# Performance work log

Measured on AMD Instinct MI355X. Metric: run time of the kernel, lower is better.

The kernel has to match this reference:

```python
import jax, jax.numpy as jnp
from jax import lax
import numpy as np

D_MODEL = 1024
BATCH = 16
SEQ = 2048
DEPTH = 1

CTX_LEN = 256
GRID_W = 64
RET_HEADS = 4
RET_DIM = 128
RET_WIDTH = RET_HEADS * RET_DIM
RET_CHUNK = 128
NA_HEADS = 8
NA_DIM = 64
NA_WIDTH = NA_HEADS * NA_DIM
NA_KH = 8
NA_KW = 16
MIX_WIDTH = RET_WIDTH + NA_WIDTH
IN_SPLITS = (RET_WIDTH, RET_WIDTH, RET_WIDTH, RET_WIDTH, NA_WIDTH, NA_WIDTH, NA_WIDTH)
IN_WIDTH = 4 * RET_WIDTH + 3 * NA_WIDTH
D_FF = 4 * D_MODEL
ROPE_BASE = 10000.0
NORM_EPS = 1e-6
N_MOD = 6
NEG_INF = -1e30


def rmsnorm(x, g):
    xf = x.astype(jnp.float32)
    y = xf * lax.rsqrt(jnp.mean(xf * xf, axis=-1, keepdims=True) + NORM_EPS)
    return (y * g.astype(jnp.float32)).astype(x.dtype)


def modulations(cvec, w_ada, b_ada):
    return jnp.split(jax.nn.silu(cvec) @ w_ada + b_ada, N_MOD, axis=-1)


def to_heads(t, n_heads):
    b, l, _ = t.shape
    return t.reshape(b, l, n_heads, -1).transpose(0, 2, 1, 3)


def axial_rope(x, pos_r, pos_c):
    d_axis = x.shape[-1] // 2
    n_freq = d_axis // 2
    inv = ROPE_BASE ** (-jnp.arange(n_freq, dtype=jnp.float32) / n_freq)

    def rot(seg, pos):
        ang = pos[:, None] * inv[None, :]
        cos, sin = jnp.cos(ang), jnp.sin(ang)
        s1 = seg[..., :n_freq].astype(jnp.float32)
        s2 = seg[..., n_freq:].astype(jnp.float32)
        return jnp.concatenate([s1 * cos - s2 * sin, s1 * sin + s2 * cos], axis=-1)

    out = jnp.concatenate([rot(x[..., :d_axis], pos_r), rot(x[..., d_axis:], pos_c)], axis=-1)
    return out.astype(x.dtype)


def retention_scan(q, k, v, log_gamma, state0, strict):
    b, h, l, dk = q.shape
    dv = v.shape[-1]
    nc = l // RET_CHUNK
    qc = (q * dk ** -0.5).reshape(b, h, nc, RET_CHUNK, dk)
    kc = k.reshape(b, h, nc, RET_CHUNK, dk)
    vc = v.reshape(b, h, nc, RET_CHUNK, dv)
    lg = log_gamma.astype(jnp.float32)[:, None]
    i = jnp.arange(RET_CHUNK, dtype=jnp.float32)
    diff = i[:, None] - i[None, :]
    mask = (diff > 0) if strict else (diff >= 0)
    decay = jnp.where(mask, jnp.exp(lg[:, :, None] * jnp.where(mask, diff, 0.0)), 0.0)
    scores = jnp.einsum('bhnid,bhnjd->bhnij', qc, kc) * decay[:, None]
    inner = jnp.einsum('bhnij,bhnje->bhnie', scores, vc)
    k_w = kc * jnp.exp(lg * (RET_CHUNK - 1.0 - i))[:, None, :, None]
    upd = jnp.einsum('bhnjd,bhnje->nbhde', k_w, vc).astype(jnp.float32)
    chunk_decay = jnp.exp(lg * RET_CHUNK)[:, :, None]

    def step(state, u):
        return chunk_decay * state + u, state

    state_final, state_prev = lax.scan(step, state0.astype(jnp.float32), upd)
    q_w = qc * jnp.exp(lg * (i + 1.0))[:, None, :, None]
    cross = jnp.einsum('bhnid,nbhde->bhnie', q_w, state_prev)
    out = (inner + cross).reshape(b, h, l, dv).astype(v.dtype)
    return out, state_final


def head_layernorm(o, w):
    of = o.astype(jnp.float32)
    mu = jnp.mean(of, axis=-1, keepdims=True)
    var = jnp.mean(jnp.square(of - mu), axis=-1, keepdims=True)
    y = (of - mu) * lax.rsqrt(var + NORM_EPS)
    b, h, l, dv = o.shape
    y = y.transpose(0, 2, 1, 3).reshape(b, l, h * dv)
    return (y * w.astype(jnp.float32)).astype(o.dtype)


def retention_mixer(q, k, v, g, qc, kc, vc, gc, log_gammas, gn_w, with_ctx_out):
    n = q.shape[1]
    tok = jnp.arange(n)
    pos_r = (tok // GRID_W).astype(jnp.float32)
    pos_c = (tok % GRID_W).astype(jnp.float32)
    q = axial_rope(to_heads(q, RET_HEADS), pos_r, pos_c)
    k = axial_rope(to_heads(k, RET_HEADS), pos_r, pos_c)
    v = to_heads(v, RET_HEADS)
    qc, kc, vc = to_heads(qc, RET_HEADS), to_heads(kc, RET_HEADS), to_heads(vc, RET_HEADS)
    b = q.shape[0]
    zero = jnp.zeros((b, RET_HEADS, RET_DIM, RET_DIM), jnp.float32)

    def flip(t):
        return jnp.flip(t, axis=2)

    ctx_f, s_f = retention_scan(qc, kc, vc, log_gammas[0], zero, False)
    lat_f, _ = retention_scan(q, k, v, log_gammas[0], s_f, False)
    ctx_b, s_b = retention_scan(flip(qc), flip(kc), flip(vc), log_gammas[1], zero, True)
    lat_b, _ = retention_scan(flip(q), flip(k), flip(v), log_gammas[1], s_b, True)
    lat = head_layernorm(lat_f + flip(lat_b), gn_w) * jax.nn.silu(g)
    ctx_out = None
    if with_ctx_out:
        ctx_out = head_layernorm(ctx_f + flip(ctx_b), gn_w) * jax.nn.silu(gc)
    return lat, ctx_out


def neighbourhood_attention(q, k, v, kc, vc, rpb):
    b, n, _ = q.shape
    rows = n // GRID_W
    kh = min(NA_KH, rows)

    def grid(t):
        return t.reshape(b, rows, GRID_W, NA_HEADS, NA_DIM).transpose(0, 3, 1, 2, 4)

    qg = grid(q) * NA_DIM ** -0.5
    kg, vg = grid(k), grid(v)
    kc, vc = to_heads(kc, NA_HEADS), to_heads(vc, NA_HEADS)
    r = jnp.arange(rows)
    row_idx = jnp.clip(r - kh // 2, 0, rows - kh)[:, None] + jnp.arange(kh)[None, :]
    nk = kh * GRID_W
    k_band = kg[:, :, row_idx].reshape(b, NA_HEADS, rows, nk, NA_DIM)
    v_band = vg[:, :, row_idx].reshape(b, NA_HEADS, rows, nk, NA_DIM)
    col = jnp.arange(GRID_W)
    col_start = jnp.clip(col - NA_KW // 2, 0, GRID_W - NA_KW)
    key_col = jnp.tile(col, kh)
    key_row = jnp.repeat(row_idx, GRID_W, axis=1)
    valid = (key_col[None, :] >= col_start[:, None]) & (key_col[None, :] < col_start[:, None] + NA_KW)
    dr = key_row - r[:, None] + (NA_KH - 1)
    dc = jnp.clip(key_col[None, :] - col[:, None] + (NA_KW - 1), 0, 2 * NA_KW - 2)
    bias = rpb[:, dr[:, None, :], dc[None, :, :]].astype(jnp.float32)
    bias = jnp.where(valid[None, None], bias, NEG_INF)
    s_loc = jnp.einsum('bhrqd,bhrkd->bhrqk', qg, k_band).astype(jnp.float32) + bias
    s_ctx = jnp.einsum('bhrqd,bhkd->bhrqk', qg, kc).astype(jnp.float32)
    p = jax.nn.softmax(jnp.concatenate([s_loc, s_ctx], axis=-1), axis=-1).astype(v.dtype)
    out = (jnp.einsum('bhrqk,bhrkd->bhrqd', p[..., :nk], v_band)
           + jnp.einsum('bhrqk,bhkd->bhrqd', p[..., nk:], vc))
    return out.transpose(0, 2, 3, 1, 4).reshape(b, n, NA_WIDTH)


def context_attention(qc, kc, vc):
    b, l, _ = qc.shape
    q, k, v = to_heads(qc, NA_HEADS), to_heads(kc, NA_HEADS), to_heads(vc, NA_HEADS)
    s = jnp.einsum('bhqd,bhkd->bhqk', q * NA_DIM ** -0.5, k).astype(jnp.float32)
    p = jax.nn.softmax(s, axis=-1).astype(v.dtype)
    o = jnp.einsum('bhqk,bhkd->bhqd', p, v)
    return o.transpose(0, 2, 1, 3).reshape(b, l, NA_WIDTH)


def squared_relu_mlp(h, w1, w2):
    return jnp.square(jax.nn.relu(h @ w1)) @ w2


def hybrid_layer(x, ctx, c, c_ctx, w_ada, b_ada, g_pre_mix, g_post_mix, g_pre_mlp, g_post_mlp,
                 w_in, ret_decay, ret_gn, na_rpb, w_out, w_mlp1, w_mlp2, update_ctx):
    sh1, sc1, gt1, sh2, sc2, gt2 = modulations(c[:, None, :], w_ada, b_ada)
    csh1, csc1, cgt1, csh2, csc2, cgt2 = modulations(c_ctx, w_ada, b_ada)
    split_at = [int(s) for s in np.cumsum(IN_SPLITS)[:-1]]
    h = rmsnorm(x, g_pre_mix) * (1.0 + sc1) + sh1
    hc = rmsnorm(ctx, g_pre_mix) * (1.0 + csc1) + csh1
    rq, rk, rv, rg, nq, nk, nv = jnp.split(h @ w_in, split_at, axis=-1)
    crq, crk, crv, crg, cnq, cnk, cnv = jnp.split(hc @ w_in, split_at, axis=-1)
    log_gammas = jax.nn.log_sigmoid(ret_decay.astype(jnp.float32))
    ret_lat, ret_ctx = retention_mixer(rq, rk, rv, rg, crq, crk, crv, crg, log_gammas, ret_gn, update_ctx)
    na_lat = neighbourhood_attention(nq, nk, nv, cnk, cnv, na_rpb)
    mix = jnp.concatenate([ret_lat, na_lat], axis=-1) @ w_out
    x = x + gt1 * rmsnorm(mix, g_post_mix)
    h2 = rmsnorm(x, g_pre_mlp) * (1.0 + sc2) + sh2
    x = x + gt2 * rmsnorm(squared_relu_mlp(h2, w_mlp1, w_mlp2), g_post_mlp)
    if update_ctx:
        na_ctx = context_attention(cnq, cnk, cnv)
        mix_c = jnp.concatenate([ret_ctx, na_ctx], axis=-1) @ w_out
        ctx = ctx + cgt1 * rmsnorm(mix_c, g_post_mix)
        hc2 = rmsnorm(ctx, g_pre_mlp) * (1.0 + csc2) + csh2
        ctx = ctx + cgt2 * rmsnorm(squared_relu_mlp(hc2, w_mlp1, w_mlp2), g_post_mlp)
    return x, ctx


def setup_inputs(seed: int = 0) -> dict:
    key = jax.random.key(seed)
    ks = jax.random.split(key, 17)

    def nrm(k, shape, s):
        return jax.random.normal(k, shape, jnp.float32) * s

    base_logit = jnp.log(2.0 ** (5.0 + jnp.arange(RET_HEADS, dtype=jnp.float32)) - 1.0)
    return {
        'x': nrm(ks[0], (BATCH, SEQ, D_MODEL), 1.0),
        'c': nrm(ks[1], (BATCH, D_MODEL), 1.0),
        'ctx': nrm(ks[2], (BATCH, CTX_LEN, D_MODEL), 1.0),
        'c_ctx': nrm(ks[3], (D_MODEL,), 1.0),
        'w_ada': nrm(ks[4], (DEPTH, D_MODEL, N_MOD * D_MODEL), D_MODEL ** -0.5),
        'b_ada': nrm(ks[5], (DEPTH, N_MOD * D_MODEL), 0.02),
        'g_pre_mix': 1.0 + nrm(ks[6], (DEPTH, D_MODEL), 0.02),
        'g_post_mix': 1.0 + nrm(ks[7], (DEPTH, D_MODEL), 0.02),
        'g_pre_mlp': 1.0 + nrm(ks[8], (DEPTH, D_MODEL), 0.02),
        'g_post_mlp': 1.0 + nrm(ks[9], (DEPTH, D_MODEL), 0.02),
        'w_in': nrm(ks[10], (DEPTH, D_MODEL, IN_WIDTH), D_MODEL ** -0.5),
        'ret_decay': base_logit[None, None, :] + nrm(ks[11], (DEPTH, 2, RET_HEADS), 0.1),
        'ret_gn': 1.0 + nrm(ks[12], (DEPTH, RET_WIDTH), 0.02),
        'na_rpb': nrm(ks[13], (DEPTH, NA_HEADS, 2 * NA_KH - 1, 2 * NA_KW - 1), 0.1),
        'w_out': nrm(ks[14], (DEPTH, MIX_WIDTH, D_MODEL), MIX_WIDTH ** -0.5),
        'w_mlp1': nrm(ks[15], (DEPTH, D_MODEL, D_FF), D_MODEL ** -0.5),
        'w_mlp2': nrm(ks[16], (DEPTH, D_FF, D_MODEL), D_FF ** -0.5),
    }


def reference(x, c, ctx, c_ctx, w_ada, b_ada, g_pre_mix, g_post_mix, g_pre_mlp, g_post_mlp,
              w_in, ret_decay, ret_gn, na_rpb, w_out, w_mlp1, w_mlp2):
    for layer in range(DEPTH):
        x, ctx = hybrid_layer(x, ctx, c, c_ctx, w_ada[layer], b_ada[layer], g_pre_mix[layer],
                              g_post_mix[layer], g_pre_mlp[layer], g_post_mlp[layer], w_in[layer],
                              ret_decay[layer], ret_gn[layer], na_rpb[layer], w_out[layer],
                              w_mlp1[layer], w_mlp2[layer], update_ctx=(layer + 1 < DEPTH))
    return x
```

## Files before the change

kernel.hip:

```cpp
#include <hip/hip_runtime.h>
#include <cstdint>
#include <cstdio>
#include <hip/hip_cooperative_groups.h>
namespace cg = cooperative_groups;

typedef unsigned short bf16_t;
typedef unsigned u32x4 __attribute__((ext_vector_type(4)));
typedef float f32x4 __attribute__((ext_vector_type(4)));

constexpr int D = 1024, NB = 16, SEQ = 2048, CTX = 256, ML = NB * SEQ, MC = NB * CTX, MT = ML + MC;
constexpr int INW = 3584, FF = 4096;
constexpr int C_RQ = 0, C_RK = 512, C_RV = 1024, C_RG = 1536, C_NQ = 2048, C_NK = 2560, C_NV = 3072;
constexpr float EPS = 1e-6f;
constexpr size_t MiB = 1u << 20;
constexpr size_t WS_MOD = 1 * MiB, WS_XN = 32 * MiB, WS_QKV = 104 * MiB, WS_HID = 104 * MiB, WS_MIX = 360 * MiB, WS_Y = 360 * MiB, WS_END = 488 * MiB;

__device__ __forceinline__ float bf2f(bf16_t v) { return __uint_as_float(((unsigned)v) << 16); }
__device__ __forceinline__ bf16_t f2bf(float f) { unsigned u = __float_as_uint(f); return (bf16_t)((u + 0x7fffu + ((u >> 16) & 1u)) >> 16); }
__device__ __forceinline__ float wave_sum(float v) {
#pragma unroll
    for (int o = 1; o < 64; o <<= 1) v += __shfl_xor(v, o);
    return v;
}
__device__ __forceinline__ float wave_max(float v) {
// ... 127 lines not shown
#undef PG8_LDA
#undef PG8_LDB
#undef PG8_MMA
#undef PG8_WAIT_V
#undef PG8_WAIT_L
#undef PG8_BAR
#undef PG8_SCHED
}
}


typedef short bf16x8_t __attribute__((ext_vector_type(8)));
typedef unsigned u32x2 __attribute__((ext_vector_type(2)));
#define MLAS __attribute__((address_space(3)))
#define MFMA16(a, b, c) __builtin_amdgcn_mfma_f32_16x16x32_bf16((a), (b), (c), 0, 0, 0)
constexpr size_t WS_RPF = 32 * MiB, WS_RPB = 424 * MiB, WS_ROPE = 1 * MiB + 512 * 1024;

__device__ __forceinline__ void rope_pair(u32x4& a, u32x4& b, const f32x4 c0, const f32x4 c1, const f32x4 s0, const f32x4 s1) {
    u32x4 oa, ob;
#pragma unroll
    for (int e = 0; e < 4; ++e) {
        const float x1l = __uint_as_float(a[e] << 16), x1h = __uint_as_float(a[e] & 0xffff0000u), x2l = __uint_as_float(b[e] << 16), x2h = __uint_as_float(b[e] & 0xffff0000u);
        const float cl = e < 2 ? c0[2 * e] : c1[2 * e - 4], ch = e < 2 ? c0[2 * e + 1] : c1[2 * e - 3], sl = e < 2 ? s0[2 * e] : s1[2 * e - 4], sh = e < 2 ? s0[2 * e + 1] : s1[2 * e - 3];
        oa[e] = pk2(x1l * cl - x2l * sl, x1h * ch - x2h * sh);
        ob[e] = pk2(x1l * sl + x2l * cl, x1h * sh + x2h * ch);
    }
    a = oa; b = ob;
}
__device__ __forceinline__ void ret_phase(MLAS unsigned char* lds, const bf16_t* __restrict__ QKV, const float* __restrict__ ret_decay, const float* __restrict__ ROPE, bf16_t* __restrict__ RPF, bf16_t* __restrict__ RPB, int G, int bx) {
    constexpr int RS = 272;
    constexpr int OFF_Q = 0, OFF_K = 128 * RS, OFF_KT = 2 * 128 * RS, OFF_VT = 3 * 128 * RS, OFF_ST = 3 * 128 * RS + 64 * RS;
    constexpr float QS = 0.08838834764831845f;
    const int tid = threadIdx.x, lane = tid & 63, w = __builtin_amdgcn_readfirstlane(tid >> 6), fr_ = lane & 15, fq_ = lane >> 4;
    for (int unit = bx; unit < 256; unit += G) {
        const int b = unit >> 4, h = (unit >> 2) & 3, dir = (unit >> 1) & 1, half = unit & 1, e0 = half * 64;
        const float lg2 = -log1pf(expf(-ret_decay[dir * 4 + h])) * 1.4426950408889634f;
        bf16_t* __restrict__ RP = dir ? RPB : RPF;
        const float cdec = exp2f(lg2 * 128.f);
        const int et = w & 3, dt0 = 4 * (w >> 2);
        const int i_ = 16 * w + fr_;
        float dbase[4], dstep[8];
#pragma unroll
        for (int jj = 0; jj < 4; ++jj) { const int x0 = dir ? 4 * fq_ + jj - i_ : i_ - 4 * fq_ - jj; dbase[jj] = exp2f(lg2 * (float)x0) * QS; }
#pragma unroll
        for (int nj = 0; nj < 8; ++nj) dstep[nj] = __uint_as_float(__builtin_amdgcn_readfirstlane(__float_as_uint(exp2f(lg2 * (dir ? 16.f : -16.f) * (float)nj))));
        const float csc = exp2f(lg2 * (dir ? (float)(128 - i_) : (float)(i_ + 1))) * QS;
        const int tok_ = tid & 127, dq = tid >> 7;
        const float ksc = exp2f(lg2 * (dir ? (float)tok_ : (float)(127 - tok_)));
        const float* ccp = ROPE + (tok_ & 63) * 32 + 8 * dq;
        const f32x4 cc0 = *(const f32x4*)(ccp), cc1 = *(const f32x4*)(ccp + 4), sc0 = *(const f32x4*)(ccp + 2048), sc1 = *(const f32x4*)(ccp + 2052);
        f32x4 st[4];
#pragma unroll
        for (int t = 0; t < 4; ++t) st[t] = (f32x4){0.f, 0.f, 0.f, 0.f};
        u32x4 pk4[4], pq4[4], pv2[2]; f32x4 pcr0, pcr1, psr0, psr1;
#define RET_ROWBASE(s_) ((s_) < 2 ? ML + b * CTX + 128 * (dir ? 1 - (s_) : (s_)) : b * SEQ + 128 * (dir ? 17 - (s_) : (s_) - 2))
#define RET_PREFETCH(s_) do { const int rb_ = RET_ROWBASE(s_); const bf16_t* rowp_ = QKV + (size_t)(rb_ + tok_) * INW; \
            _Pragma("unroll") for (int p = 0; p < 4; ++p) pk4[p] = *(const u32x4*)(rowp_ + C_RK + h * 128 + 8 * (dq + 4 * p)); \
            _Pragma("unroll") for (int p = 0; p < 2; ++p) pv2[p] = *(const u32x4*)(rowp_ + C_RV + h * 128 + e0 + 8 * (dq + 4 * p)); \
            if ((s_) >= 2) { _Pragma("unroll") for (int p = 0; p < 4; ++p) pq4[p] = *(const u32x4*)(rowp_ + C_RQ + h * 128 + 8 * (dq + 4 * p)); \
                const float* crp_ = ROPE + (((rb_ - b * SEQ) + tok_) >> 6) * 32 + 8 * dq; pcr0 = *(const f32x4*)(crp_); pcr1 = *(const f32x4*)(crp_ + 4); psr0 = *(const f32x4*)(crp_ + 2048); psr1 = *(const f32x4*)(crp_ + 2052); } } while (0)
        RET_PREFETCH(0);
        for (int s = 0; s < 18; ++s) {
            const bool isctx = s < 2;
            const int rowbase = RET_ROWBASE(s);
            int fr = fr_, fq = fq_, tok = tok_; asm volatile("" : "+v"(fr), "+v"(fq), "+v"(tok));
            __syncthreads();
            if (s > 0) {
#pragma unroll
                for (int t = 0; t < 4; ++t) { u32x2 pk; pk.x = pk2(st[t][0], st[t][1]); pk.y = pk2(st[t][2], st[t][3]);
                    *(MLAS u32x2*)(lds + OFF_ST + (16 * et + fr) * RS + (16 * (dt0 + t) + 4 * fq) * 2) = pk; }
            }
            if (!isctx) {
                rope_pair(pq4[0], pq4[1], pcr0, pcr1, psr0, psr1); rope_pair(pq4[2], pq4[3], cc0, cc1, sc0, sc1);
#pragma unroll
                for (int p = 0; p < 4; ++p) *(MLAS u32x4*)(lds + OFF_Q + tok * RS + (dq + 4 * p) * 16) = pq4[p];
                rope_pair(pk4[0], pk4[1], pcr0, pcr1, psr0, psr1); rope_pair(pk4[2], pk4[3], cc0, cc1, sc0, sc1);
#pragma unroll
                for (int p = 0; p < 4; ++p) *(MLAS u32x4*)(lds + OFF_K + tok * RS + (dq + 4 * p) * 16) = pk4[p];
            }
#pragma unroll
            for (int p = 0; p < 4; ++p) {
                const int dg = dq + 4 * p;
#pragma unroll
                for (int q = 0; q < 4; ++q) {
                    const unsigned wd = pk4[p][q];
                    const unsigned pr2 = pk2(__uint_as_float(wd << 16) * ksc, __uint_as_float(wd & 0xffff0000u) * ksc);
                    *(MLAS bf16_t*)(lds + OFF_KT + (8 * dg + 2 * q) * RS + tok * 2) = (bf16_t)(pr2 & 0xffffu);
                    *(MLAS bf16_t*)(lds + OFF_KT + (8 * dg + 2 * q + 1) * RS + tok * 2) = (bf16_t)(pr2 >> 16);
                }
            }
#pragma unroll
            for (int p = 0; p < 2; ++p) {
                const int dg = dq + 4 * p;
#pragma unroll
                for (int q = 0; q < 8; ++q) { const unsigned wd = pv2[p][q >> 1]; *(MLAS bf16_t*)(lds + OFF_VT + (8 * dg + q) * RS + tok * 2) = (bf16_t)((q & 1) ? (wd >> 16) : (wd & 0xffffu)); }
            }
            __builtin_amdgcn_sched_barrier(0);
            if (s + 1 < 18) RET_PREFETCH(s + 1);
            __syncthreads();
            if (!isctx) {
                const int i = 16 * w + fr;
                bf16x8_t aq[4];
#pragma unroll
                for (int ks = 0; ks < 4; ++ks) aq[ks] = *(const MLAS bf16x8_t*)(lds + OFF_Q + i * RS + (32 * ks + 8 * fq) * 2);
                f32x4 o[4];
#pragma unroll
                for (int ne = 0; ne < 4; ++ne) o[ne] = (f32x4){0.f, 0.f, 0.f, 0.f};
#pragma unroll
                for (int ne = 0; ne < 4; ++ne)
#pragma unroll
                    for (int ks = 0; ks < 4; ++ks) { const bf16x8_t bs = *(const MLAS bf16x8_t*)(lds + OFF_ST + (16 * ne + fr) * RS + (32 * ks + 8 * fq) * 2); o[ne] = MFMA16(bs, aq[ks], o[ne]); }
#pragma unroll
                for (int ne = 0; ne < 4; ++ne) o[ne] = o[ne] * csc;
                __builtin_amdgcn_sched_barrier(0);
                f32x4 sacc[8];
#pragma unroll
                for (int nj = 0; nj < 8; ++nj) { sacc[nj] = (f32x4){0.f, 0.f, 0.f, 0.f};
#pragma unroll
                    for (int ks = 0; ks < 4; ++ks) { const bf16x8_t kf = *(const MLAS bf16x8_t*)(lds + OFF_K + (16 * nj + fr) * RS + (32 * ks + 8 * fq) * 2); sacc[nj] = MFMA16(kf, aq[ks], sacc[nj]); } }
                __builtin_amdgcn_sched_barrier(0);
#pragma unroll
                for (int nj = 0; nj < 8; ++nj) {
                    float pv[4];
#pragma unroll
                    for (int jj = 0; jj < 4; ++jj) { const int j = 16 * nj + 4 * fq + jj; const bool ok = dir ? j > i : j <= i; pv[jj] = ok ? sacc[nj][jj] * dbase[jj] * dstep[nj] : 0.f; }
                    u32x2 pk; pk.x = pk2(pv[0], pv[1]); pk.y = pk2(pv[2], pv[3]);
                    *(MLAS u32x2*)(lds + OFF_Q + i * RS + (16 * nj + 4 * fq) * 2) = pk;
                }
                __builtin_amdgcn_sched_barrier(0);
#pragma unroll
                for (int ks = 0; ks < 4; ++ks) { const bf16x8_t bp = *(const MLAS bf16x8_t*)(lds + OFF_Q + i * RS + (32 * ks + 8 * fq) * 2);
#pragma unroll
                    for (int ne = 0; ne < 4; ++ne) { const bf16x8_t av = *(const MLAS bf16x8_t*)(lds + OFF_VT + (16 * ne + fr) * RS + (32 * ks + 8 * fq) * 2); o[ne] = MFMA16(av, bp, o[ne]); } }
#pragma unroll
                for (int ne = 0; ne < 4; ++ne) { u32x2 pk; pk.x = pk2(o[ne][0], o[ne][1]); pk.y = pk2(o[ne][2], o[ne][3]); *(u32x2*)(RP + (size_t)(rowbase + i) * 512 + h * 128 + e0 + 16 * ne + 4 * fq) = pk; }
            }
            __builtin_amdgcn_sched_barrier(0);
#pragma unroll
            for (int t = 0; t < 4; ++t) st[t] = st[t] * cdec;
#pragma unroll
            for (int ks = 0; ks < 4; ++ks) { const bf16x8_t bv = *(const MLAS bf16x8_t*)(lds + OFF_VT + (16 * et + fr) * RS + (32 * ks + 8 * fq) * 2);
#pragma unroll
                for (int t = 0; t < 4; ++t) { const bf16x8_t ak = *(const MLAS bf16x8_t*)(lds + OFF_KT + (16 * (dt0 + t) + fr) * RS + (32 * ks + 8 * fq) * 2); st[t] = MFMA16(ak, bv, st[t]); } }
        }
        __syncthreads();
#undef RET_ROWBASE
#undef RET_PREFETCH
    }
}
__device__ __forceinline__ void ret_combine(const bf16_t* __restrict__ RPF, const bf16_t* __restrict__ RPB, const bf16_t* __restrict__ QKV, const float* __restrict__ gn, bf16_t* __restrict__ MIX, int gw, int NGW, int lane) {
    const int col = (lane >> 4) * 128 + 8 * (lane & 15);
    f32x4 g0 = *(const f32x4*)(gn + col), g1 = *(const f32x4*)(gn + col + 4);
    for (int row = gw; row < ML; row += NGW) {
        const u32x4 av = *(const u32x4*)(RPF + (size_t)row * 512 + col), bv = *(const u32x4*)(RPB + (size_t)row * 512 + col);
        const u32x4 gv = *(const u32x4*)(QKV + (size_t)row * INW + C_RG + col);
        f32x4 v0, v1;
        v0.x = __uint_as_float(av.x << 16) + __uint_as_float(bv.x << 16); v0.y = __uint_as_float(av.x & 0xffff0000u) + __uint_as_float(bv.x & 0xffff0000u);
        v0.z = __uint_as_float(av.y << 16) + __uint_as_float(bv.y << 16); v0.w = __uint_as_float(av.y & 0xffff0000u) + __uint_as_float(bv.y & 0xffff0000u);
        v1.x = __uint_as_float(av.z << 16) + __uint_as_float(bv.z << 16); v1.y = __uint_as_float(av.z & 0xffff0000u) + __uint_as_float(bv.z & 0xffff0000u);
        v1.z = __uint_as_float(av.w << 16) + __uint_as_float(bv.w << 16); v1.w = __uint_as_float(av.w & 0xffff0000u) + __uint_as_float(bv.w & 0xffff0000u);
        float sm = (v0.x + v0.y) + (v0.z + v0.w) + (v1.x + v1.y) + (v1.z + v1.w);
#pragma unroll
        for (int o = 1; o < 16; o <<= 1) sm += __shfl_xor(sm, o);
        const float mean = sm * (1.f / 128.f);
        v0 = v0 - mean; v1 = v1 - mean;
        float sq = (v0.x * v0.x + v0.y * v0.y) + (v0.z * v0.z + v0.w * v0.w) + (v1.x * v1.x + v1.y * v1.y) + (v1.z * v1.z + v1.w * v1.w);
#pragma unroll
        for (int o = 1; o < 16; o <<= 1) sq += __shfl_xor(sq, o);
        const float rstd = rsqrtf(sq * (1.f / 128.f) + EPS);
        float y[8];
#pragma unroll
        for (int e = 0; e < 4; ++e) { y[e] = v0[e] * rstd * g0[e]; y[4 + e] = v1[e] * rstd * g1[e]; }
#pragma unroll
        for (int e = 0; e < 8; ++e) { const unsigned wd = gv[e >> 1]; const float g = (e & 1) ? __uint_as_float(wd & 0xffff0000u) : __uint_as_float(wd << 16); y[e] *= g / (1.f + __expf(-g)); }
        u32x4 ov; ov.x = pk2(y[0], y[1]); ov.y = pk2(y[2], y[3]); ov.z = pk2(y[4], y[5]); ov.w = pk2(y[6], y[7]);
        *(u32x4*)(MIX + (size_t)row * D + col) = ov;
    }
}


struct Na2Ctx { MLAS unsigned char* lds; int fr, fq, qrow, qcol, rs, cs, cb_lo; };
template <int PASS, int T0, int NT, int NDT, int VS, int OFF_K, int OFF_V, int RING>
__device__ __forceinline__ void na2_pass(const Na2Ctx& c, const int dt0, const bf16x8_t qf0, const bf16x8_t qf1, f32x4 (&o)[NDT], float& m, float& l, const unsigned (&baddr)[12]) {
    constexpr float SC = 0.125f * 1.4426950408889634f;
    const int fr = c.fr, fq = c.fq;
    __builtin_amdgcn_sched_barrier(0);
    f32x4 sa[NT];
#pragma unroll
    for (int t = 0; t < NT; ++t) {
        const int kidx = PASS == 0 ? 16 * t : ((c.rs + (T0 + t) / 3) % RING) * 64 + 16 * (c.cb_lo + (T0 + t) % 3);
        const MLAS unsigned char* kp = c.lds + OFF_K + (kidx + fr) * 144 + 16 * fq;
        const bf16x8_t k0 = *(const MLAS bf16x8_t*)(kp), k1 = *(const MLAS bf16x8_t*)(kp + 64);
// ... 285 lines not shown
#pragma unroll
                for (int u = 0; u < 16; ++u)
#pragma unroll
                    for (int r = 0; r < 17; ++r) acc[r] += sl[r * 1024 + k0 + u] * wv[u];
            }
#pragma unroll
            for (int r = 0; r < 17; ++r) red[(wave * 17 + r) * 64 + lane] = acc[r];
            __syncthreads();
            for (int e = tid; e < 17 * 64; e += NTHR) { const int r = e >> 6, cc = e & 63; float s = b_ada[bx * 64 + cc];
#pragma unroll
                for (int w = 0; w < 8; ++w) s += red[(w * 17 + r) * 64 + cc];
                MOD[r * 6144 + bx * 64 + cc] = s; }
            __syncthreads();
        }
        if (bx == G - 1) { float* ROPE = (float*)(ws + WS_ROPE);
            for (int e = tid; e < 64 * 32; e += NTHR) { const float inv = exp2f(-(float)(e & 31) * (13.287712379549449f / 32.f)); const float ang = (float)(e >> 5) * inv; ROPE[e] = cosf(ang); ROPE[2048 + e] = sinf(ang); } }
        LAS float* scr = (LAS float*)(lds + wave * 16384);
        constexpr int I_IN = (D / 64) * (INW / 32), I_O = (D / 64) * (D / 32), I_1 = (D / 64) * (FF / 32), I_2 = (FF / 64) * (D / 32);
        for (int it = gw; it < I_IN + I_O + I_1 + I_2; it += NGW) {
            int r = it;
            if (r < I_IN) { transpose_item(w_in, D, INW, WinT, scr, r, lane); continue; } r -= I_IN;
            if (r < I_O) { transpose_item(w_out, D, D, WoutT, scr, r, lane); continue; } r -= I_O;
            if (r < I_1) { transpose_item(w_mlp1, D, FF, W1T, scr, r, lane); continue; } r -= I_1;
            transpose_item(w_mlp2, FF, D, W2T, scr, r, lane);
        }
    }
    SEAM(0);
    if (IN(1)) {
        const int rpw = (MT + NGW - 1) / NGW, r0 = gw * rpw, r1 = min(MT, r0 + rpw);
        int curb = -1; f32x4 Bc[4], Cc[4], v[4], nv[4];
        if (r0 < r1) { const float* src = r0 < ML ? x + (size_t)r0 * D : ctx + (size_t)(r0 - ML) * D;
// ... 17 lines not shown
                u32x2 pk; pk.x = pk2(o.x, o.y); pk.y = pk2(o.z, o.w);
                *(u32x2*)(XN + (size_t)row * D + 256 * j + 4 * lane) = pk;
            }
#pragma unroll
            for (int j = 0; j < 4; ++j) v[j] = nv[j];
        }
    }
    SEAM(1);
    if (IN(2)) {
        pg8::Gemm g{XN, WinT, MT, INW, D}; pg8::StaticOrder S; S.init(MT, INW, G, bx);
        pg8::EpiBf16<0> E{QKV, INW};
        pg8::gemm_phase(lds, g, S, E);
    }
    SEAM(2);
    if (IN(4)) {
        ret_phase(lds, QKV, args.in[11], (const float*)(ws + WS_ROPE), (bf16_t*)(ws + WS_RPF), (bf16_t*)(ws + WS_RPB), G, vcu);
        __syncthreads();
        na2_phase(lds, QKV, args.in[13], MIX, out, out + (size_t)ML * 8 * 64, G, vcu);
    }
    if (IN(4) && IN(5)) GSYNC();
    if (IN(4)) ret_combine((const bf16_t*)(ws + WS_RPF), (const bf16_t*)(ws + WS_RPB), QKV, args.in[12], MIX, gw, NGW, lane);
    SEAM(4);
    if (IN(5)) {
        pg8::Gemm g{MIX, WoutT, ML, D, D}; pg8::StaticOrder S; S.init(ML, D, G, bx);
        pg8::EpiBf16<0> E{(bf16_t*)(ws + WS_RPB), D};
        pg8::gemm_phase(lds, g, S, E);
    }
    SEAM(5);
    if (IN(6)) {
        const bf16_t* T = (const bf16_t*)(ws + WS_RPB);
        {
        bf16_t* H2w = H2;
        const int rpw = (ML + NGW - 1) / NGW, r0 = gw * rpw, r1 = min(ML, r0 + rpw);
        int curb = -1; f32x4 Ac[4], Bc[4], Cc[4], xv[4], nx[4]; u32x2 tv[4], nt[4];
        if (r0 < r1) {
#pragma unroll
// ... 105 lines not shown
```

Measured before the change: 1.284 ms.

## Parallelize retention scan across chunks with per-chunk state updates and prefix scan

Replaces the sequential per-(batch,head,dir) retention loop over 18 chunks with three phases. First, a chunk-parallel pass computes per-chunk K^T·V state updates for both directions. Then a grid-wide scan accumulates decayed states, and a final chunk-parallel pass does the intra-chunk attention plus cross-chunk contribution, fusing the group-norm and swish gating that used to live in a separate combine pass. This exposes far more parallel units than the original 256 serial ones and removes the intermediate forward/backward partial-output buffers. The cost is an extra grid sync and extra global traffic for the per-chunk states.

```diff
diff --git a/kernel.hip b/kernel.hip
--- a/kernel.hip
+++ b/kernel.hip
@@ -165,6 +165,8 @@
 typedef unsigned u32x2 __attribute__((ext_vector_type(2)));
 #define MLAS __attribute__((address_space(3)))
 #define MFMA16(a, b, c) __builtin_amdgcn_mfma_f32_16x16x32_bf16((a), (b), (c), 0, 0, 0)
+constexpr int NTHR_ = 512;
+constexpr size_t WS_UF = 32 * MiB, WS_UB = 424 * MiB;
 constexpr size_t WS_RPF = 32 * MiB, WS_RPB = 424 * MiB, WS_ROPE = 1 * MiB + 512 * 1024;
 
 __device__ __forceinline__ void rope_pair(u32x4& a, u32x4& b, const f32x4 c0, const f32x4 c1, const f32x4 s0, const f32x4 s1) {
@@ -178,155 +180,193 @@
     }
     a = oa; b = ob;
 }
-__device__ __forceinline__ void ret_phase(MLAS unsigned char* lds, const bf16_t* __restrict__ QKV, const float* __restrict__ ret_decay, const float* __restrict__ ROPE, bf16_t* __restrict__ RPF, bf16_t* __restrict__ RPB, int G, int bx) {
-    constexpr int RS = 272;
-    constexpr int OFF_Q = 0, OFF_K = 128 * RS, OFF_KT = 2 * 128 * RS, OFF_VT = 3 * 128 * RS, OFF_ST = 3 * 128 * RS + 64 * RS;
+
+__device__ __forceinline__ void retu_phase(MLAS unsigned char* lds, const bf16_t* __restrict__ QKV, const float* __restrict__ ret_decay, const float* __restrict__ ROPE, bf16_t* __restrict__ UF, bf16_t* __restrict__ UB, int G, int bx) {
+    constexpr int RS = 272, OFF_KT = 0, OFF_VF = 128 * RS, OFF_VB = 2 * 128 * RS;
+    const int tid = threadIdx.x, lane = tid & 63, w = __builtin_amdgcn_readfirstlane(tid >> 6), fr_ = lane & 15, fq_ = lane >> 4;
+    const int tok_ = tid & 127, dq = tid >> 7;
+    const float* ccp = ROPE + (tok_ & 63) * 32 + 8 * dq;
+    const f32x4 cc0 = *(const f32x4*)(ccp), cc1 = *(const f32x4*)(ccp + 4), sc0 = *(const f32x4*)(ccp + 2048), sc1 = *(const f32x4*)(ccp + 2052);
+#pragma nounroll
+    for (int unit = bx; unit < 64 * 18; unit += G) {
+        const int bh = unit / 18, c = unit % 18, b = bh >> 2, h = bh & 3;
+        const bool isctx = c < 2;
+        const int rowbase = isctx ? ML + b * CTX + 128 * c : b * SEQ + 128 * (c - 2);
+        const float lgf2 = ROPE[4096 + (h * 2) * 16], lgb2 = ROPE[4096 + (h * 2 + 1) * 16];
+        int fr = fr_, fq = fq_, tok = tok_; asm volatile("" : "+v"(fr), "+v"(fq), "+v"(tok));
+        const float ksf = __builtin_amdgcn_exp2f(lgf2 * (float)(127 - tok)), ksb = __builtin_amdgcn_exp2f(lgb2 * (float)tok);
+        const bf16_t* rowp = QKV + (size_t)(rowbase + tok) * INW;
+        u32x4 pk4[4], pv4[4];
+#pragma unroll
+        for (int p = 0; p < 4; ++p) { pk4[p] = *(const u32x4*)(rowp + C_RK + h * 128 + 8 * (dq + 4 * p)); pv4[p] = *(const u32x4*)(rowp + C_RV + h * 128 + 8 * (dq + 4 * p)); }
+        if (!isctx) {
+            const float* crp = ROPE + (((rowbase - b * SEQ) + tok) >> 6) * 32 + 8 * dq;
+            const f32x4 cr0 = *(const f32x4*)(crp), cr1 = *(const f32x4*)(crp + 4), sr0 = *(const f32x4*)(crp + 2048), sr1 = *(const f32x4*)(crp + 2052);
+            rope_pair(pk4[0], pk4[1], cr0, cr1, sr0, sr1); rope_pair(pk4[2], pk4[3], cc0, cc1, sc0, sc1);
+        }
+        __syncthreads();
+#pragma unroll
+        for (int p = 0; p < 4; ++p) {
+            const int dg = dq + 4 * p;
+#pragma unroll
+            for (int q = 0; q < 8; ++q) { const unsigned wd = pk4[p][q >> 1]; *(MLAS bf16_t*)(lds + OFF_KT + (8 * dg + q) * RS + tok * 2) = (bf16_t)((q & 1) ? (wd >> 16) : (wd & 0xffffu)); }
+#pragma unroll
+            for (int q = 0; q < 4; ++q) {
+                const unsigned wd = pv4[p][q]; const float vl = __uint_as_float(wd << 16), vh = __uint_as_float(wd & 0xffff0000u);
+                const unsigned pf = pk2(vl * ksf, vh * ksf), pb = pk2(vl * ksb, vh * ksb);
+                *(MLAS bf16_t*)(lds + OFF_VF + (8 * dg + 2 * q) * RS + tok * 2) = (bf16_t)(pf & 0xffffu); *(MLAS bf16_t*)(lds + OFF_VF + (8 * dg + 2 * q + 1) * RS + tok * 2) = (bf16_t)(pf >> 16);
+                *(MLAS bf16_t*)(lds + OFF_VB + (8 * dg + 2 * q) * RS + tok * 2) = (bf16_t)(pb & 0xffffu); *(MLAS bf16_t*)(lds + OFF_VB + (8 * dg + 2 * q + 1) * RS + tok * 2) = (bf16_t)(pb >> 16);
+            }
+        }
+        __syncthreads();
+        bf16x8_t bvf[4], bvb[4];
+#pragma unroll
+        for (int ks = 0; ks < 4; ++ks) { bvf[ks] = *(const MLAS bf16x8_t*)(lds + OFF_VF + (16 * w + fr) * RS + (32 * ks + 8 * fq) * 2); bvb[ks] = *(const MLAS bf16x8_t*)(lds + OFF_VB + (16 * w + fr) * RS + (32 * ks + 8 * fq) * 2); }
+        const int sf = isctx ? c : c, sb = isctx ? 1 - c : 19 - c;
+        bf16_t* uf = UF + ((size_t)(bh * 18 + sf) * 128 + 16 * w + fr) * 128 + 4 * fq;
+        bf16_t* ub = UB + ((size_t)(bh * 18 + sb) * 128 + 16 * w + fr) * 128 + 4 * fq;
+#pragma unroll
+        for (int dt = 0; dt < 8; ++dt) {
+            f32x4 af = (f32x4){0.f, 0.f, 0.f, 0.f}, ab = (f32x4){0.f, 0.f, 0.f, 0.f};
+#pragma unroll
+            for (int ks = 0; ks < 4; ++ks) { const bf16x8_t ak = *(const MLAS bf16x8_t*)(lds + OFF_KT + (16 * dt + fr) * RS + (32 * ks + 8 * fq) * 2); af = MFMA16(ak, bvf[ks], af); ab = MFMA16(ak, bvb[ks], ab); }
+            u32x2 pf, pb; pf.x = pk2(af[0], af[1]); pf.y = pk2(af[2], af[3]); pb.x = pk2(ab[0], ab[1]); pb.y = pk2(ab[2], ab[3]);
+            *(u32x2*)(uf + 16 * dt) = pf; *(u32x2*)(ub + 16 * dt) = pb;
+        }
+    }
+    __syncthreads();
+}
+__device__ __forceinline__ void rets_phase(const float* __restrict__ RETC, bf16_t* __restrict__ UF, bf16_t* __restrict__ UB, int G, int bx) {
+    const int nthr = G * NTHR_;
+    for (int task = bx * NTHR_ + (int)threadIdx.x; task < 128 * 2048; task += nthr) {
+        const int bd = task >> 11, g8 = task & 2047, bh = bd >> 1, dir = bd & 1, h = bh & 3;
+        const float cdec = RETC[(h * 2 + dir) * 16 + 9];
+        bf16_t* base = (dir ? UB : UF) + (size_t)bh * 18 * 16384 + g8 * 8;
+        float st[8];
+#pragma unroll
+        for (int e = 0; e < 8; ++e) st[e] = 0.f;
+#pragma unroll
+        for (int bt = 0; bt < 2; ++bt) {
+            u32x4 u[9];
+#pragma unroll
+            for (int k = 0; k < 9; ++k) u[k] = *(const u32x4*)(base + (size_t)(9 * bt + k) * 16384);
+#pragma unroll
+            for (int k = 0; k < 9; ++k) {
+                if (9 * bt + k >= 2) { u32x4 o; o.x = pk2(st[0], st[1]); o.y = pk2(st[2], st[3]); o.z = pk2(st[4], st[5]); o.w = pk2(st[6], st[7]);
+                    *(u32x4*)(base + (size_t)(9 * bt + k) * 16384) = o; }
+#pragma unroll
+                for (int e = 0; e < 4; ++e) { st[2 * e] = st[2 * e] * cdec + __uint_as_float(u[k][e] << 16); st[2 * e + 1] = st[2 * e + 1] * cdec + __uint_as_float(u[k][e] & 0xffff0000u); }
+            }
+        }
+    }
+}
+__device__ __forceinline__ void reto_phase(MLAS unsigned char* lds, const bf16_t* __restrict__ QKV, const float* __restrict__ ret_decay, const float* __restrict__ ROPE, const float* __restrict__ gn,
+                                           const bf16_t* __restrict__ UF, const bf16_t* __restrict__ UB, bf16_t* __restrict__ MIX, int G, int bx) {
+    constexpr int RS = 272, OFF_Q = 0, OFF_K = 128 * RS, OFF_VT = 2 * 128 * RS, OFF_ST = 3 * 128 * RS;
     constexpr float QS = 0.08838834764831845f;
     const int tid = threadIdx.x, lane = tid & 63, w = __builtin_amdgcn_readfirstlane(tid >> 6), fr_ = lane & 15, fq_ = lane >> 4;
-    for (int unit = bx; unit < 256; unit += G) {
-        const int b = unit >> 4, h = (unit >> 2) & 3, dir = (unit >> 1) & 1, half = unit & 1, e0 = half * 64;
-        const float lg2 = -log1pf(expf(-ret_decay[dir * 4 + h])) * 1.4426950408889634f;
-        bf16_t* __restrict__ RP = dir ? RPB : RPF;
-        const float cdec = exp2f(lg2 * 128.f);
-        const int et = w & 3, dt0 = 4 * (w >> 2);
-        const int i_ = 16 * w + fr_;
-        float dbase[4], dstep[8];
-#pragma unroll
-        for (int jj = 0; jj < 4; ++jj) { const int x0 = dir ? 4 * fq_ + jj - i_ : i_ - 4 * fq_ - jj; dbase[jj] = exp2f(lg2 * (float)x0) * QS; }
-#pragma unroll
-        for (int nj = 0; nj < 8; ++nj) dstep[nj] = __uint_as_float(__builtin_amdgcn_readfirstlane(__float_as_uint(exp2f(lg2 * (dir ? 16.f : -16.f) * (float)nj))));
-        const float csc = exp2f(lg2 * (dir ? (float)(128 - i_) : (float)(i_ + 1))) * QS;
-        const int tok_ = tid & 127, dq = tid >> 7;
-        const float ksc = exp2f(lg2 * (dir ? (float)tok_ : (float)(127 - tok_)));
-        const float* ccp = ROPE + (tok_ & 63) * 32 + 8 * dq;
-        const f32x4 cc0 = *(const f32x4*)(ccp), cc1 = *(const f32x4*)(ccp + 4), sc0 = *(const f32x4*)(ccp + 2048), sc1 = *(const f32x4*)(ccp + 2052);
-        f32x4 st[4];
-#pragma unroll
-        for (int t = 0; t < 4; ++t) st[t] = (f32x4){0.f, 0.f, 0.f, 0.f};
-        u32x4 pk4[4], pq4[4], pv2[2]; f32x4 pcr0, pcr1, psr0, psr1;
-#define RET_ROWBASE(s_) ((s_) < 2 ? ML + b * CTX + 128 * (dir ? 1 - (s_) : (s_)) : b * SEQ + 128 * (dir ? 17 - (s_) : (s_) - 2))
-#define RET_PREFETCH(s_) do { const int rb_ = RET_ROWBASE(s_); const bf16_t* rowp_ = QKV + (size_t)(rb_ + tok_) * INW; \
-            _Pragma("unroll") for (int p = 0; p < 4; ++p) pk4[p] = *(const u32x4*)(rowp_ + C_RK + h * 128 + 8 * (dq + 4 * p)); \
-            _Pragma("unroll") for (int p = 0; p < 2; ++p) pv2[p] = *(const u32x4*)(rowp_ + C_RV + h * 128 + e0 + 8 * (dq + 4 * p)); \
-            if ((s_) >= 2) { _Pragma("unroll") for (int p = 0; p < 4; ++p) pq4[p] = *(const u32x4*)(rowp_ + C_RQ + h * 128 + 8 * (dq + 4 * p)); \
-                const float* crp_ = ROPE + (((rb_ - b * SEQ) + tok_) >> 6) * 32 + 8 * dq; pcr0 = *(const f32x4*)(crp_); pcr1 = *(const f32x4*)(crp_ + 4); psr0 = *(const f32x4*)(crp_ + 2048); psr1 = *(const f32x4*)(crp_ + 2052); } } while (0)
-        RET_PREFETCH(0);
-        for (int s = 0; s < 18; ++s) {
-            const bool isctx = s < 2;
-            const int rowbase = RET_ROWBASE(s);
-            int fr = fr_, fq = fq_, tok = tok_; asm volatile("" : "+v"(fr), "+v"(fq), "+v"(tok));
-            __syncthreads();
-            if (s > 0) {
-#pragma unroll
-                for (int t = 0; t < 4; ++t) { u32x2 pk; pk.x = pk2(st[t][0], st[t][1]); pk.y = pk2(st[t][2], st[t][3]);
-                    *(MLAS u32x2*)(lds + OFF_ST + (16 * et + fr) * RS + (16 * (dt0 + t) + 4 * fq) * 2) = pk; }
-            }
-            if (!isctx) {
-                rope_pair(pq4[0], pq4[1], pcr0, pcr1, psr0, psr1); rope_pair(pq4[2], pq4[3], cc0, cc1, sc0, sc1);
-#pragma unroll
-                for (int p = 0; p < 4; ++p) *(MLAS u32x4*)(lds + OFF_Q + tok * RS + (dq + 4 * p) * 16) = pq4[p];
-                rope_pair(pk4[0], pk4[1], pcr0, pcr1, psr0, psr1); rope_pair(pk4[2], pk4[3], cc0, cc1, sc0, sc1);
-#pragma unroll
-                for (int p = 0; p < 4; ++p) *(MLAS u32x4*)(lds + OFF_K + tok * RS + (dq + 4 * p) * 16) = pk4[p];
-            }
-#pragma unroll
-            for (int p = 0; p < 4; ++p) {
-                const int dg = dq + 4 * p;
-#pragma unroll
-                for (int q = 0; q < 4; ++q) {
-                    const unsigned wd = pk4[p][q];
-                    const unsigned pr2 = pk2(__uint_as_float(wd << 16) * ksc, __uint_as_float(wd & 0xffff0000u) * ksc);
-                    *(MLAS bf16_t*)(lds + OFF_KT + (8 * dg + 2 * q) * RS + tok * 2) = (bf16_t)(pr2 & 0xffffu);
-                    *(MLAS bf16_t*)(lds + OFF_KT + (8 * dg + 2 * q + 1) * RS + tok * 2) = (bf16_t)(pr2 >> 16);
-                }
-            }
-#pragma unroll
-            for (int p = 0; p < 2; ++p) {
-                const int dg = dq + 4 * p;
-#pragma unroll
-                for (int q = 0; q < 8; ++q) { const unsigned wd = pv2[p][q >> 1]; *(MLAS bf16_t*)(lds + OFF_VT + (8 * dg + q) * RS + tok * 2) = (bf16_t)((q & 1) ? (wd >> 16) : (wd & 0xffffu)); }
-            }
-            __builtin_amdgcn_sched_barrier(0);
-            if (s + 1 < 18) RET_PREFETCH(s + 1);
-            __syncthreads();
-            if (!isctx) {
-                const int i = 16 * w + fr;
-                bf16x8_t aq[4];
-#pragma unroll
-                for (int ks = 0; ks < 4; ++ks) aq[ks] = *(const MLAS bf16x8_t*)(lds + OFF_Q + i * RS + (32 * ks + 8 * fq) * 2);
-                f32x4 o[4];
-#pragma unroll
-                for (int ne = 0; ne < 4; ++ne) o[ne] = (f32x4){0.f, 0.f, 0.f, 0.f};
-#pragma unroll
-                for (int ne = 0; ne < 4; ++ne)
-#pragma unroll
-                    for (int ks = 0; ks < 4; ++ks) { const bf16x8_t bs = *(const MLAS bf16x8_t*)(lds + OFF_ST + (16 * ne + fr) * RS + (32 * ks + 8 * fq) * 2); o[ne] = MFMA16(bs, aq[ks], o[ne]); }
-#pragma unroll
-                for (int ne = 0; ne < 4; ++ne) o[ne] = o[ne] * csc;
-                __builtin_amdgcn_sched_barrier(0);
-                f32x4 sacc[8];
-#pragma unroll
-                for (int nj = 0; nj < 8; ++nj) { sacc[nj] = (f32x4){0.f, 0.f, 0.f, 0.f};
-#pragma unroll
-                    for (int ks = 0; ks < 4; ++ks) { const bf16x8_t kf = *(const MLAS bf16x8_t*)(lds + OFF_K + (16 * nj + fr) * RS + (32 * ks + 8 * fq) * 2); sacc[nj] = MFMA16(kf, aq[ks], sacc[nj]); } }
-                __builtin_amdgcn_sched_barrier(0);
-#pragma unroll
-                for (int nj = 0; nj < 8; ++nj) {
-                    float pv[4];
-#pragma unroll
-                    for (int jj = 0; jj < 4; ++jj) { const int j = 16 * nj + 4 * fq + jj; const bool ok = dir ? j > i : j <= i; pv[jj] = ok ? sacc[nj][jj] * dbase[jj] * dstep[nj] : 0.f; }
-                    u32x2 pk; pk.x = pk2(pv[0], pv[1]); pk.y = pk2(pv[2], pv[3]);
-                    *(MLAS u32x2*)(lds + OFF_Q + i * RS + (16 * nj + 4 * fq) * 2) = pk;
-                }
-                __builtin_amdgcn_sched_barrier(0);
-#pragma unroll
-                for (int ks = 0; ks < 4; ++ks) { const bf16x8_t bp = *(const MLAS bf16x8_t*)(lds + OFF_Q + i * RS + (32 * ks + 8 * fq) * 2);
-#pragma unroll
-                    for (int ne = 0; ne < 4; ++ne) { const bf16x8_t av = *(const MLAS bf16x8_t*)(lds + OFF_VT + (16 * ne + fr) * RS + (32 * ks + 8 * fq) * 2); o[ne] = MFMA16(av, bp, o[ne]); } }
-#pragma unroll
-                for (int ne = 0; ne < 4; ++ne) { u32x2 pk; pk.x = pk2(o[ne][0], o[ne][1]); pk.y = pk2(o[ne][2], o[ne][3]); *(u32x2*)(RP + (size_t)(rowbase + i) * 512 + h * 128 + e0 + 16 * ne + 4 * fq) = pk; }
-            }
-            __builtin_amdgcn_sched_barrier(0);
-#pragma unroll
-            for (int t = 0; t < 4; ++t) st[t] = st[t] * cdec;
-#pragma unroll
-            for (int ks = 0; ks < 4; ++ks) { const bf16x8_t bv = *(const MLAS bf16x8_t*)(lds + OFF_VT + (16 * et + fr) * RS + (32 * ks + 8 * fq) * 2);
-#pragma unroll
-                for (int t = 0; t < 4; ++t) { const bf16x8_t ak = *(const MLAS bf16x8_t*)(lds + OFF_KT + (16 * (dt0 + t) + fr) * RS + (32 * ks + 8 * fq) * 2); st[t] = MFMA16(ak, bv, st[t]); } }
-        }
-        __syncthreads();
-#undef RET_ROWBASE
-#undef RET_PREFETCH
-    }
-}
-__device__ __forceinline__ void ret_combine(const bf16_t* __restrict__ RPF, const bf16_t* __restrict__ RPB, const bf16_t* __restrict__ QKV, const float* __restrict__ gn, bf16_t* __restrict__ MIX, int gw, int NGW, int lane) {
-    const int col = (lane >> 4) * 128 + 8 * (lane & 15);
-    f32x4 g0 = *(const f32x4*)(gn + col), g1 = *(const f32x4*)(gn + col + 4);
-    for (int row = gw; row < ML; row += NGW) {
-        const u32x4 av = *(const u32x4*)(RPF + (size_t)row * 512 + col), bv = *(const u32x4*)(RPB + (size_t)row * 512 + col);
-        const u32x4 gv = *(const u32x4*)(QKV + (size_t)row * INW + C_RG + col);
-        f32x4 v0, v1;
-        v0.x = __uint_as_float(av.x << 16) + __uint_as_float(bv.x << 16); v0.y = __uint_as_float(av.x & 0xffff0000u) + __uint_as_float(bv.x & 0xffff0000u);
-        v0.z = __uint_as_float(av.y << 16) + __uint_as_float(bv.y << 16); v0.w = __uint_as_float(av.y & 0xffff0000u) + __uint_as_float(bv.y & 0xffff0000u);
-        v1.x = __uint_as_float(av.z << 16) + __uint_as_float(bv.z << 16); v1.y = __uint_as_float(av.z & 0xffff0000u) + __uint_as_float(bv.z & 0xffff0000u);
-        v1.z = __uint_as_float(av.w << 16) + __uint_as_float(bv.w << 16); v1.w = __uint_as_float(av.w & 0xffff0000u) + __uint_as_float(bv.w & 0xffff0000u);
-        float sm = (v0.x + v0.y) + (v0.z + v0.w) + (v1.x + v1.y) + (v1.z + v1.w);
-#pragma unroll
-        for (int o = 1; o < 16; o <<= 1) sm += __shfl_xor(sm, o);
-        const float mean = sm * (1.f / 128.f);
-        v0 = v0 - mean; v1 = v1 - mean;
-        float sq = (v0.x * v0.x + v0.y * v0.y) + (v0.z * v0.z + v0.w * v0.w) + (v1.x * v1.x + v1.y * v1.y) + (v1.z * v1.z + v1.w * v1.w);
-#pragma unroll
-        for (int o = 1; o < 16; o <<= 1) sq += __shfl_xor(sq, o);
-        const float rstd = rsqrtf(sq * (1.f / 128.f) + EPS);
-        float y[8];
-#pragma unroll
-        for (int e = 0; e < 4; ++e) { y[e] = v0[e] * rstd * g0[e]; y[4 + e] = v1[e] * rstd * g1[e]; }
-#pragma unroll
-        for (int e = 0; e < 8; ++e) { const unsigned wd = gv[e >> 1]; const float g = (e & 1) ? __uint_as_float(wd & 0xffff0000u) : __uint_as_float(wd << 16); y[e] *= g / (1.f + __expf(-g)); }
-        u32x4 ov; ov.x = pk2(y[0], y[1]); ov.y = pk2(y[2], y[3]); ov.z = pk2(y[4], y[5]); ov.w = pk2(y[6], y[7]);
-        *(u32x4*)(MIX + (size_t)row * D + col) = ov;
-    }
+    const int tok_ = tid & 127, dq = tid >> 7;
+    const float* ccp = ROPE + (tok_ & 63) * 32 + 8 * dq;
+    const f32x4 cc0 = *(const f32x4*)(ccp), cc1 = *(const f32x4*)(ccp + 4), sc0 = *(const f32x4*)(ccp + 2048), sc1 = *(const f32x4*)(ccp + 2052);
+#pragma nounroll
+    for (int unit = bx; unit < 64 * 16; unit += G) {
+        const int bh = unit >> 4, n = unit & 15, b = bh >> 2, h = bh & 3;
+        const int rowbase = b * SEQ + 128 * n;
+        const float* rcf = ROPE + 4096 + (h * 2) * 16; const float* rcb = rcf + 16;
+        const float lgf2 = rcf[0], lgb2 = rcb[0];
+        int fr = fr_, fq = fq_, tok = tok_; asm volatile("" : "+v"(fr), "+v"(fq), "+v"(tok));
+        const int i = 16 * w + fr;
+        float dbf[4], dbb[4], dsf[8], dsb[8];
+#pragma unroll
+        for (int jj = 0; jj < 4; ++jj) { dbf[jj] = __builtin_amdgcn_exp2f(lgf2 * (float)(i - 4 * fq - jj)) * QS; dbb[jj] = __builtin_amdgcn_exp2f(lgb2 * (float)(4 * fq + jj - i)) * QS; }
+#pragma unroll
+        for (int nj = 0; nj < 8; ++nj) { dsf[nj] = rcf[1 + nj]; dsb[nj] = rcb[1 + nj]; }
+        const float cscf = __builtin_amdgcn_exp2f(lgf2 * (float)(i + 1)) * QS, cscb = __builtin_amdgcn_exp2f(lgb2 * (float)(128 - i)) * QS;
+        const bf16_t* rowp = QKV + (size_t)(rowbase + tok) * INW;
+        u32x4 pq4[4], pk4[4], pv4[4], sfr[4], sbr[4];
+#pragma unroll
+        for (int p = 0; p < 4; ++p) { pq4[p] = *(const u32x4*)(rowp + C_RQ + h * 128 + 8 * (dq + 4 * p)); pk4[p] = *(const u32x4*)(rowp + C_RK + h * 128 + 8 * (dq + 4 * p)); pv4[p] = *(const u32x4*)(rowp + C_RV + h * 128 + 8 * (dq + 4 * p)); }
+        const bf16_t* sfp = UF + (size_t)(bh * 18 + 2 + n) * 16384; const bf16_t* sbp = UB + (size_t)(bh * 18 + 17 - n) * 16384;
+#pragma unroll
+        for (int p = 0; p < 4; ++p) { const int ck = tid + 512 * p; sfr[p] = *(const u32x4*)(sfp + ck * 8); sbr[p] = *(const u32x4*)(sbp + ck * 8); }
+        { const float* crp = ROPE + ((128 * n + tok) >> 6) * 32 + 8 * dq;
+          const f32x4 cr0 = *(const f32x4*)(crp), cr1 = *(const f32x4*)(crp + 4), sr0 = *(const f32x4*)(crp + 2048), sr1 = *(const f32x4*)(crp + 2052);
+          rope_pair(pq4[0], pq4[1], cr0, cr1, sr0, sr1); rope_pair(pq4[2], pq4[3], cc0, cc1, sc0, sc1);
+          rope_pair(pk4[0], pk4[1], cr0, cr1, sr0, sr1); rope_pair(pk4[2], pk4[3], cc0, cc1, sc0, sc1); }
+        __syncthreads();
+#pragma unroll
+        for (int p = 0; p < 4; ++p) {
+            const int dg = dq + 4 * p;
+            *(MLAS u32x4*)(lds + OFF_Q + tok * RS + dg * 16) = pq4[p];
+            *(MLAS u32x4*)(lds + OFF_K + tok * RS + dg * 16) = pk4[p];
+#pragma unroll
+            for (int q = 0; q < 8; ++q) { const unsigned wd = pv4[p][q >> 1]; *(MLAS bf16_t*)(lds + OFF_VT + (8 * dg + q) * RS + tok * 2) = (bf16_t)((q & 1) ? (wd >> 16) : (wd & 0xffffu)); }
+            const int ck = tid + 512 * p; *(MLAS u32x4*)(lds + OFF_ST + (ck >> 4) * RS + (ck & 15) * 16) = sfr[p];
+        }
+        __syncthreads();
+        bf16x8_t aq[4];
+#pragma unroll
+        for (int ks = 0; ks < 4; ++ks) aq[ks] = *(const MLAS bf16x8_t*)(lds + OFF_Q + i * RS + (32 * ks + 8 * fq) * 2);
+        f32x4 o[8];
+#pragma unroll
+        for (int ne = 0; ne < 8; ++ne) { o[ne] = (f32x4){0.f, 0.f, 0.f, 0.f};
+#pragma unroll
+            for (int ks = 0; ks < 4; ++ks) { const bf16x8_t bs = *(const MLAS bf16x8_t*)(lds + OFF_ST + (16 * ne + fr) * RS + (32 * ks + 8 * fq) * 2); o[ne] = MFMA16(bs, aq[ks], o[ne]); }
+            o[ne] = o[ne] * cscf; }
+        __builtin_amdgcn_sched_barrier(0);
+        __syncthreads();
+#pragma unroll
+        for (int p = 0; p < 4; ++p) { const int ck = tid + 512 * p; *(MLAS u32x4*)(lds + OFF_ST + (ck >> 4) * RS + (ck & 15) * 16) = sbr[p]; }
+        f32x4 sacc[8];
+#pragma unroll
+        for (int nj = 0; nj < 8; ++nj) { sacc[nj] = (f32x4){0.f, 0.f, 0.f, 0.f};
+#pragma unroll
+            for (int ks = 0; ks < 4; ++ks) { const bf16x8_t kf = *(const MLAS bf16x8_t*)(lds + OFF_K + (16 * nj + fr) * RS + (32 * ks + 8 * fq) * 2); sacc[nj] = MFMA16(kf, aq[ks], sacc[nj]); } }
+        __builtin_amdgcn_sched_barrier(0);
+        __syncthreads();
+        {
+#pragma unroll
+            for (int ne = 0; ne < 8; ++ne) { f32x4 ob = (f32x4){0.f, 0.f, 0.f, 0.f};
+#pragma unroll
+                for (int ks = 0; ks < 4; ++ks) { const bf16x8_t bs = *(const MLAS bf16x8_t*)(lds + OFF_ST + (16 * ne + fr) * RS + (32 * ks + 8 * fq) * 2); ob = MFMA16(bs, aq[ks], ob); }
+                o[ne] = o[ne] + ob * cscb; }
+        }
+        __builtin_amdgcn_sched_barrier(0);
+#pragma unroll
+        for (int nj = 0; nj < 8; ++nj) {
+            float pv[4];
+#pragma unroll
+            for (int jj = 0; jj < 4; ++jj) { const int j = 16 * nj + 4 * fq + jj; pv[jj] = sacc[nj][jj] * (j <= i ? dbf[jj] * dsf[nj] : dbb[jj] * dsb[nj]); }
+            u32x2 pk; pk.x = pk2(pv[0], pv[1]); pk.y = pk2(pv[2], pv[3]);
+            *(MLAS u32x2*)(lds + OFF_Q + i * RS + (16 * nj + 4 * fq) * 2) = pk;
+        }
+        __builtin_amdgcn_sched_barrier(0);
+#pragma unroll
+        for (int ks = 0; ks < 4; ++ks) { const bf16x8_t bp = *(const MLAS bf16x8_t*)(lds + OFF_Q + i * RS + (32 * ks + 8 * fq) * 2);
+#pragma unroll
+            for (int ne = 0; ne < 8; ++ne) { const bf16x8_t av = *(const MLAS bf16x8_t*)(lds + OFF_VT + (16 * ne + fr) * RS + (32 * ks + 8 * fq) * 2); o[ne] = MFMA16(av, bp, o[ne]); } }
+        __builtin_amdgcn_sched_barrier(0);
+        float s1 = 0.f;
+#pragma unroll
+        for (int ne = 0; ne < 8; ++ne) s1 += (o[ne][0] + o[ne][1]) + (o[ne][2] + o[ne][3]);
+        s1 += __shfl_xor(s1, 16); s1 += __shfl_xor(s1, 32);
+        const float mean = s1 * (1.f / 128.f); float s2 = 0.f;
+#pragma unroll
+        for (int ne = 0; ne < 8; ++ne) { o[ne] = o[ne] - mean; s2 += (o[ne][0] * o[ne][0] + o[ne][1] * o[ne][1]) + (o[ne][2] * o[ne][2] + o[ne][3] * o[ne][3]); }
+        s2 += __shfl_xor(s2, 16); s2 += __shfl_xor(s2, 32);
+        const float rstd = rsqrtf(s2 * (1.f / 128.f) + EPS);
+        const bf16_t* gp = QKV + (size_t)(rowbase + i) * INW + C_RG + h * 128 + 4 * fq;
+        bf16_t* op = MIX + (size_t)(rowbase + i) * D + h * 128 + 4 * fq;
+#pragma unroll
+        for (int ne = 0; ne < 8; ++ne) {
+            const u32x2 gv = *(const u32x2*)(gp + 16 * ne); const f32x4 gw4 = *(const f32x4*)(gn + h * 128 + 16 * ne + 4 * fq);
+            const float g0 = __uint_as_float(gv.x << 16), g1 = __uint_as_float(gv.x & 0xffff0000u), g2 = __uint_as_float(gv.y << 16), g3 = __uint_as_float(gv.y & 0xffff0000u);
+            const float y0 = o[ne][0] * rstd * gw4[0] * (g0 * __builtin_amdgcn_rcpf(1.f + __builtin_amdgcn_exp2f(-1.4426950408889634f * g0))), y1 = o[ne][1] * rstd * gw4[1] * (g1 * __builtin_amdgcn_rcpf(1.f + __builtin_amdgcn_exp2f(-1.4426950408889634f * g1)));
+            const float y2 = o[ne][2] * rstd * gw4[2] * (g2 * __builtin_amdgcn_rcpf(1.f + __builtin_amdgcn_exp2f(-1.4426950408889634f * g2))), y3 = o[ne][3] * rstd * gw4[3] * (g3 * __builtin_amdgcn_rcpf(1.f + __builtin_amdgcn_exp2f(-1.4426950408889634f * g3)));
+            u32x2 pk; pk.x = pk2(y0, y1); pk.y = pk2(y2, y3); *(u32x2*)(op + 16 * ne) = pk;
+        }
+    }
+    __syncthreads();
 }
 
 
@@ -642,7 +682,9 @@
             __syncthreads();
         }
         if (bx == G - 1) { float* ROPE = (float*)(ws + WS_ROPE);
-            for (int e = tid; e < 64 * 32; e += NTHR) { const float inv = exp2f(-(float)(e & 31) * (13.287712379549449f / 32.f)); const float ang = (float)(e >> 5) * inv; ROPE[e] = cosf(ang); ROPE[2048 + e] = sinf(ang); } }
+            for (int e = tid; e < 64 * 32; e += NTHR) { const float inv = exp2f(-(float)(e & 31) * (13.287712379549449f / 32.f)); const float ang = (float)(e >> 5) * inv; ROPE[e] = cosf(ang); ROPE[2048 + e] = sinf(ang); }
+            if (tid < 8) { const int h_ = tid >> 1, dir_ = tid & 1; const float lg2_ = -log1pf(expf(-args.in[11][dir_ * 4 + h_])) * 1.4426950408889634f; float* rc = ROPE + 4096 + tid * 16;
+                rc[0] = lg2_; for (int nj = 0; nj < 8; ++nj) rc[1 + nj] = exp2f((dir_ ? 16.f : -16.f) * lg2_ * (float)nj); rc[9] = exp2f(128.f * lg2_); } }
         LAS float* scr = (LAS float*)(lds + wave * 16384);
         constexpr int I_IN = (D / 64) * (INW / 32), I_O = (D / 64) * (D / 32), I_1 = (D / 64) * (FF / 32), I_2 = (FF / 64) * (D / 32);
         for (int it = gw; it < I_IN + I_O + I_1 + I_2; it += NGW) {
@@ -690,12 +732,13 @@
     }
     SEAM(2);
     if (IN(4)) {
-        ret_phase(lds, QKV, args.in[11], (const float*)(ws + WS_ROPE), (bf16_t*)(ws + WS_RPF), (bf16_t*)(ws + WS_RPB), G, vcu);
-        __syncthreads();
+        retu_phase(lds, QKV, args.in[11], (const float*)(ws + WS_ROPE), (bf16_t*)(ws + WS_UF), (bf16_t*)(ws + WS_UB), G, vcu);
         na2_phase(lds, QKV, args.in[13], MIX, out, out + (size_t)ML * 8 * 64, G, vcu);
     }
     if (IN(4) && IN(5)) GSYNC();
-    if (IN(4)) ret_combine((const bf16_t*)(ws + WS_RPF), (const bf16_t*)(ws + WS_RPB), QKV, args.in[12], MIX, gw, NGW, lane);
+    if (IN(4)) rets_phase((const float*)(ws + WS_ROPE) + 4096, (bf16_t*)(ws + WS_UF), (bf16_t*)(ws + WS_UB), G, bx);
+    if (IN(4) && IN(5)) GSYNC();
+    if (IN(4)) reto_phase(lds, QKV, args.in[11], (const float*)(ws + WS_ROPE), args.in[12], (const bf16_t*)(ws + WS_UF), (const bf16_t*)(ws + WS_UB), MIX, G, vcu);
     SEAM(4);
     if (IN(5)) {
         pg8::Gemm g{MIX, WoutT, ML, D, D}; pg8::StaticOrder S; S.init(ML, D, G, bx);
```

Result: no change. 1.274 ms (-0.8%).
